# Kernel optimization log

Measured on AMD Instinct MI355X. Metric: run time of the kernel, lower is better.

Reference implementation:

```python
import jax, jax.numpy as jnp
from jax import lax

D_MODEL = 1024
BATCH = 8
SEQ = 2048
DEPTH = 2
DEC_BATCH = 32
DEC_SEQ = 64
PAST_LEN = 2048

CHUNK = 64
N_MIXERS = 2
N_GLA_LAYERS = (DEPTH + 1) // 2
N_FOX_LAYERS = DEPTH // 2

GLA_HEADS = 4
GLA_DK = D_MODEL // 2 // GLA_HEADS
GLA_DV = D_MODEL // GLA_HEADS
GLA_HK = GLA_HEADS * GLA_DK
GLA_HV = GLA_HEADS * GLA_DV
GLA_GATE_RANK = 16
GLA_GATE_TAU = 16.0
GLA_IN = 2 * GLA_HK + 2 * GLA_HV + GLA_GATE_RANK

FOX_HEADS = 16
FOX_HD = D_MODEL // FOX_HEADS
FOX_HW = FOX_HEADS * FOX_HD
FOX_IN = 3 * FOX_HW + FOX_HEADS
FOX_QBLOCK = 128
FOX_FORGET_BIAS_INIT = 3.0

D_FF = -(-8 * D_MODEL // (3 * 256)) * 256
EPS = 1e-6
MASK_VALUE = -1e30


def rmsnorm(x, g):
    xf = x.astype(jnp.float32)
    y = xf * lax.rsqrt(jnp.mean(xf * xf, axis=-1, keepdims=True) + EPS)
    return (y * g.astype(jnp.float32)).astype(x.dtype)


def swiglu(h, w_in, w_down):
    gu = h @ w_in
    gate, up = jnp.split(gu, [D_FF], axis=-1)
    return (jax.nn.silu(gate) * up) @ w_down


def gla_recurrence(q, k, v, g, s0):
    B, T = q.shape[:2]
    n = -(-T // CHUNK)
    pad = n * CHUNK - T

    def pad_t(a):
        return jnp.pad(a, ((0, 0), (0, pad), (0, 0), (0, 0)))

    def to_blocks(a):
        return a.reshape(B, n, CHUNK, a.shape[2], a.shape[3]).transpose(1, 0, 3, 2, 4)

    qc = to_blocks(pad_t(q)).astype(jnp.float32)
    kc = to_blocks(pad_t(k)).astype(jnp.float32)
    vc = to_blocks(pad_t(v)).astype(jnp.float32)
    gc = to_blocks(pad_t(g)).astype(jnp.float32)
    b = jnp.cumsum(gc, axis=3)
    b_last = b[:, :, :, -1:, :]
    qe = qc * jnp.exp(b) * (GLA_DK ** -0.5)
    ke = kc * jnp.exp(-b)
    kd = kc * jnp.exp(b_last - b)
    causal = jnp.tril(jnp.ones((CHUNK, CHUNK), dtype=bool))
    a = jnp.where(causal, jnp.einsum('nbhtd,nbhsd->nbhts', qe, ke), 0.0)
    o_intra = jnp.einsum('nbhts,nbhsv->nbhtv', a, vc)

    def step(s, xs):
        qe_c, kd_c, v_c, dec_c = xs
        o = jnp.einsum('bhtd,bhdv->bhtv', qe_c, s)
        s = s * dec_c[..., None] + jnp.einsum('bhsd,bhsv->bhdv', kd_c, v_c)
        return s, o

    s_fin, o_inter = lax.scan(step, s0.astype(jnp.float32),
                              (qe, kd, vc, jnp.exp(b_last[:, :, :, 0, :])))
    o = (o_intra + o_inter).transpose(1, 0, 3, 2, 4).reshape(B, n * CHUNK, GLA_HEADS, GLA_DV)[:, :T]
    return o.astype(q.dtype), s_fin.astype(s0.dtype)


def gla_mixer(h, s0, w_in, w_g2, b_g, norm_g, w_out):
    B, T, _ = h.shape
    proj = h @ w_in
    q, k, v, r, gl = jnp.split(proj, [GLA_HK, 2 * GLA_HK, 2 * GLA_HK + GLA_HV, 2 * GLA_HK + 2 * GLA_HV], axis=-1)
    q = q.reshape(B, T, GLA_HEADS, GLA_DK)
    k = k.reshape(B, T, GLA_HEADS, GLA_DK)
    v = v.reshape(B, T, GLA_HEADS, GLA_DV)
    g = (jax.nn.log_sigmoid((gl @ w_g2 + b_g).astype(jnp.float32)) / GLA_GATE_TAU)
    g = g.reshape(B, T, GLA_HEADS, GLA_DK)
    o, s = gla_recurrence(q, k, v, g, s0)
    o = rmsnorm(o, norm_g.reshape(GLA_HEADS, GLA_DV)).reshape(B, T, GLA_HV)
    return (o * jax.nn.silu(r)) @ w_out, s


def fox_attend(q, k, v, c_q, c_k, q_pos, k_pos):
    s = jnp.einsum('bqhd,bkhd->bhqk', q, k).astype(jnp.float32) * (FOX_HD ** -0.5)
    bias = c_q.transpose(0, 2, 1)[:, :, :, None] - c_k.transpose(0, 2, 1)[:, :, None, :]
    mask = k_pos[None, :] <= q_pos[:, None]
    p = jax.nn.softmax(jnp.where(mask, s + bias, MASK_VALUE), axis=-1)
    return jnp.einsum('bhqk,bkhd->bqhd', p.astype(v.dtype), v)


def fox_project(h, w_in, b_f):
    B, T, _ = h.shape
    proj = h @ w_in
    q, k, v, fl = jnp.split(proj, [FOX_HW, 2 * FOX_HW, 3 * FOX_HW], axis=-1)
    q = q.reshape(B, T, FOX_HEADS, FOX_HD)
    k = k.reshape(B, T, FOX_HEADS, FOX_HD)
    v = v.reshape(B, T, FOX_HEADS, FOX_HD)
    logf = jax.nn.log_sigmoid((fl + b_f).astype(jnp.float32))
    return q, k, v, logf


def fox_mixer_prompt(h, w_in, b_f, w_out):
    B, T, _ = h.shape
    q, k, v, logf = fox_project(h, w_in, b_f)
    c = jnp.cumsum(logf, axis=1)
    nb = T // FOX_QBLOCK
    qb = q.reshape(B, nb, FOX_QBLOCK, FOX_HEADS, FOX_HD).transpose(1, 0, 2, 3, 4)
    cb = c.reshape(B, nb, FOX_QBLOCK, FOX_HEADS).transpose(1, 0, 2, 3)
    pos = jnp.arange(T, dtype=jnp.int32)
    pb = pos.reshape(nb, FOX_QBLOCK)
    o = lax.map(lambda xs: fox_attend(xs[0], k, v, xs[1], c, xs[2], pos), (qb, cb, pb))
    o = o.transpose(1, 0, 2, 3, 4).reshape(B, T, FOX_HW)
    return o @ w_out, k, v, logf.astype(h.dtype)


def fox_mixer_sample(h, k_cache, v_cache, logf_cache, w_in, b_f, w_out):
    B, S, _ = h.shape
    P = k_cache.shape[1]
    q, k, v, logf = fox_project(h, w_in, b_f)
    k_all = jnp.concatenate([k_cache.astype(k.dtype), k], axis=1)
    v_all = jnp.concatenate([v_cache.astype(v.dtype), v], axis=1)
    c = jnp.cumsum(jnp.concatenate([logf_cache.astype(jnp.float32), logf], axis=1), axis=1)
    k_pos = jnp.arange(P + S, dtype=jnp.int32)
    q_pos = P + jnp.arange(S, dtype=jnp.int32)
    o = fox_attend(q, k_all, v_all, c[:, P:], c, q_pos, k_pos).reshape(B, S, FOX_HW)
    return o @ w_out, k, v, logf.astype(h.dtype)


def setup_inputs(seed: int = 0) -> dict:
    key = jax.random.key(seed)
    ks = jax.random.split(key, 24)
    nrm = lambda k, shape, scale: jax.random.normal(k, shape, jnp.float32) * scale
    return {
        "x_prompt": nrm(ks[0], (BATCH, SEQ, D_MODEL), 1.0),
        "x_sample": nrm(ks[1], (DEC_BATCH, DEC_SEQ, D_MODEL), 1.0),
        "state_gla": nrm(ks[2], (N_GLA_LAYERS, DEC_BATCH, GLA_HEADS, GLA_DK, GLA_DV), 0.5),
        "cache_fox_k": nrm(ks[3], (N_FOX_LAYERS, DEC_BATCH, PAST_LEN, FOX_HEADS, FOX_HD), 1.0),
        "cache_fox_v": nrm(ks[4], (N_FOX_LAYERS, DEC_BATCH, PAST_LEN, FOX_HEADS, FOX_HD), 1.0),
        "cache_fox_logf": jax.nn.log_sigmoid(FOX_FORGET_BIAS_INIT + nrm(ks[5], (N_FOX_LAYERS, DEC_BATCH, PAST_LEN, FOX_HEADS), 1.0)),
        "norm_mix": 1.0 + nrm(ks[6], (DEPTH, D_MODEL), 0.02),
        "gla_w_in": nrm(ks[7], (N_GLA_LAYERS, D_MODEL, GLA_IN), D_MODEL ** -0.5),
        "gla_w_g2": nrm(ks[8], (N_GLA_LAYERS, GLA_GATE_RANK, GLA_HK), GLA_GATE_RANK ** -0.5),
        "gla_b_g": nrm(ks[9], (N_GLA_LAYERS, GLA_HK), 0.1),
        "gla_norm": 1.0 + nrm(ks[10], (N_GLA_LAYERS, GLA_HV), 0.02),
        "gla_w_out": nrm(ks[11], (N_GLA_LAYERS, GLA_HV, D_MODEL), GLA_HV ** -0.5),
        "fox_w_in": nrm(ks[12], (N_FOX_LAYERS, D_MODEL, FOX_IN), D_MODEL ** -0.5),
        "fox_b_f": FOX_FORGET_BIAS_INIT + nrm(ks[13], (N_FOX_LAYERS, FOX_HEADS), 0.1),
        "fox_w_out": nrm(ks[14], (N_FOX_LAYERS, FOX_HW, D_MODEL), FOX_HW ** -0.5),
        "norm_ffn": 1.0 + nrm(ks[15], (DEPTH, D_MODEL), 0.02),
        "ffn_w_in": nrm(ks[16], (DEPTH, D_MODEL, 2 * D_FF), D_MODEL ** -0.5),
        "ffn_w_down": nrm(ks[17], (DEPTH, D_FF, D_MODEL), D_FF ** -0.5),
        "norm_final": 1.0 + nrm(ks[18], (D_MODEL,), 0.02),
    }


def reference(x_prompt, x_sample, state_gla, cache_fox_k, cache_fox_v, cache_fox_logf,
              norm_mix, gla_w_in, gla_w_g2, gla_b_g, gla_norm, gla_w_out,
              fox_w_in, fox_b_f, fox_w_out, norm_ffn, ffn_w_in, ffn_w_down, norm_final):
    xp, xs = x_prompt, x_sample
    gla_sp, gla_ss = [], []
    fox_kp, fox_vp, fox_fp, fox_ks, fox_vs, fox_fs = [], [], [], [], [], []
    for i in range(DEPTH):
        j = i // N_MIXERS
        hp = rmsnorm(xp, norm_mix[i])
        hs = rmsnorm(xs, norm_mix[i])
        if i % N_MIXERS == 0:
            s0 = jnp.zeros((xp.shape[0], GLA_HEADS, GLA_DK, GLA_DV), xp.dtype)
            op, sp = gla_mixer(hp, s0, gla_w_in[j], gla_w_g2[j], gla_b_g[j], gla_norm[j], gla_w_out[j])
            os_, ss = gla_mixer(hs, state_gla[j], gla_w_in[j], gla_w_g2[j], gla_b_g[j], gla_norm[j], gla_w_out[j])
            gla_sp.append(sp)
            gla_ss.append(ss)
        else:
            op, kp, vp, fp = fox_mixer_prompt(hp, fox_w_in[j], fox_b_f[j], fox_w_out[j])
            os_, ks_, vs_, fs_ = fox_mixer_sample(hs, cache_fox_k[j], cache_fox_v[j], cache_fox_logf[j],
                                                 fox_w_in[j], fox_b_f[j], fox_w_out[j])
            fox_kp.append(kp); fox_vp.append(vp); fox_fp.append(fp)
            fox_ks.append(ks_); fox_vs.append(vs_); fox_fs.append(fs_)
        xp = xp + op
        xs = xs + os_
        xp = xp + swiglu(rmsnorm(xp, norm_ffn[i]), ffn_w_in[i], ffn_w_down[i])
        xs = xs + swiglu(rmsnorm(xs, norm_ffn[i]), ffn_w_in[i], ffn_w_down[i])
    y_prompt = rmsnorm(xp, norm_final)
    y_sample = rmsnorm(xs, norm_final)
    gla_state_p = jnp.stack(gla_sp, axis=0)
    gla_state_s = jnp.stack(gla_ss, axis=0)
    fox_k_p = jnp.stack(fox_kp, axis=0)
    fox_v_p = jnp.stack(fox_vp, axis=0)
    fox_logf_p = jnp.stack(fox_fp, axis=0)
    fox_k_s = jnp.stack(fox_ks, axis=0)
    fox_v_s = jnp.stack(fox_vs, axis=0)
    fox_logf_s = jnp.stack(fox_fs, axis=0)
    return (y_prompt, y_sample, gla_state_p, fox_k_p, fox_v_p, fox_logf_p,
            gla_state_s, fox_k_s, fox_v_s, fox_logf_s)
```

## Files before the change

kernel.hip:

```cpp
#include <hip/hip_runtime.h>
#include <hip/hip_cooperative_groups.h>
#include <cstdio>
#include <cstdint>
#include <cmath>
namespace cg = cooperative_groups;
#define MK_MULTI 0
namespace pg8 {
#define PG8_LAS __attribute__((address_space(3)))
typedef unsigned short bf16_t;
typedef short bf16x8 __attribute__((ext_vector_type(8)));
typedef float f32x4 __attribute__((ext_vector_type(4)));
typedef unsigned u32x4 __attribute__((ext_vector_type(4)));
constexpr int BM = 256, BK = 64, HALF = 128, HTB = HALF * BK * 2  , STAGE_BYTES = 8 * HTB, NXCD = 8, WGM = 8;

__host__ __device__ __forceinline__ int lds_byte(int r, int c) { const int st = (r >> 4) * 2 + (c >> 5), rr = r & 15, cc = c & 31, ob = rr * 64 + cc * 2; return st * 1024 + (ob ^ (((ob >> 9) & 1) << 5)); }
__host__ __device__ __forceinline__ void stage_rc(int b, int& R, int& C) { const int st = b / 1024, sb = b % 1024, swz = sb ^ (((sb >> 9) & 1) << 5); R = (st >> 1) * 16 + swz / 64; C = (st & 1) * 32 + (swz % 64) / 2; }
__host__ __device__ __forceinline__ int perm32(int rho) { const int n = rho >> 4, i = rho & 15; return 8 * (i >> 2) + 4 * n + (i & 3); }

struct Unit { int pm, pn; };
struct Gemm { const bf16_t* A; const bf16_t* Bt; int M, N, K; };

struct StaticOrder {
    int nM, nN, nwg, G, c;
    __host__ __device__ void init(int M, int N, int G_, int c_) { nM = M / BM; nN = N / BM; nwg = nM * nN; G = G_; c = c_; }
// ... 216 lines not shown
__device__ __forceinline__ void xcd_barrier(const XcdBarrier& b) {
    asm volatile("s_waitcnt vmcnt(0)" ::: "memory");
    __syncthreads();
    if (threadIdx.x == 0) {
        unsigned* bar = b.bar;
        __builtin_amdgcn_s_waitcnt(0);
        unsigned nloc = b.st[0], nx = b.st[1];
        if (nloc == 0u) { xcd_barrier_complete(bar, b.x, nloc, nx); b.st[0] = nloc; b.st[1] = nx; }
        const unsigned old = xb_add(&bar[XB_XSUB(b.x)], 1u);
        const unsigned gen = old / nloc;
        if (old + 1u == (gen + 1u) * nloc) {
            __builtin_amdgcn_fence(__ATOMIC_RELEASE, "agent");
            asm volatile("s_waitcnt vmcnt(0)" ::: "memory");
            const unsigned og = xb_add(&bar[XB_TOP], 1u);
            const unsigned tg = og / nx;
            if (og + 1u == (tg + 1u) * nx) xb_add(&bar[XB_TOPGEN], 1u);
            else XB_SPIN(xb_ld(&bar[XB_TOPGEN]) == tg, bar);
            __builtin_amdgcn_fence(__ATOMIC_ACQUIRE, "agent");
            xb_add(&bar[XB_XGEN(b.x)], 1u);
            asm volatile("s_waitcnt vmcnt(0)" ::: "memory");
        } else {
            XB_SPIN(xb_ld(&bar[XB_XGEN(b.x)]) == gen, bar);
            __builtin_amdgcn_fence(__ATOMIC_ACQUIRE, "agent");
            asm volatile("s_waitcnt vmcnt(0)" ::: "memory");
        }
    }
    __syncthreads();
}

__device__ __forceinline__ void tr_item(const float* __restrict__ W, int K, int N, int nsrc0, bf16_t* WT, int drow0, const float* __restrict__ gain, LAS float* scr, int k0, int lane) {
    const int n = nsrc0 + (lane & 31);
    float wv_[32];
    const float* wp_ = W + (size_t)(k0 + (lane >> 5)) * N + ((n < N) ? n : 0);
#pragma unroll
    for (int i = 0; i < 32; ++i) wv_[i] = wp_[(size_t)(2 * i) * N];
#pragma unroll
    for (int i = 0; i < 32; ++i) {
        const int kk = 2 * i + (lane >> 5);
        float v = (n < N) ? wv_[i] : 0.f;
        if (gain) v *= gain[k0 + kk];
        scr[kk * 33 + (lane & 31)] = v;
    }
    asm volatile("s_waitcnt lgkmcnt(0)" ::: "memory");
    const int c = lane & 7;
#pragma unroll
    for (int j = 0; j < 4; ++j) {
        const int nn = (lane >> 3) + 8 * j; const LAS float* s = scr + (8 * c) * 33 + nn;
        u32x4 o; o.x = pk(s[0 * 33], s[1 * 33]); o.y = pk(s[2 * 33], s[3 * 33]); o.z = pk(s[4 * 33], s[5 * 33]); o.w = pk(s[6 * 33], s[7 * 33]);
        *(u32x4*)(WT + (size_t)(drow0 + nn) * K + k0 + 8 * c) = o;
    }
    asm volatile("s_waitcnt lgkmcnt(0)" ::: "memory");
}

__device__ __forceinline__ void p0_prologue(const Args& a, LAS unsigned char* lds, int vcu, int G) {
    const int tid = threadIdx.x, lane = tid & 63, wave = tid >> 6;
    LAS float* scr = (LAS float*)(lds + wave * 16384);
    const int gw = vcu * 8 + wave, NGW = G * 8;
    unsigned char* ws = a.ws;
    constexpr int I_IN = 16 * 104, I_OUT = 16 * 32, I_FI = 16 * 176, I_FD = 44 * 32;
    constexpr int NITEMS = 2 * I_IN + 2 * I_OUT + 2 * I_FI + 2 * I_FD;
    for (int it = gw; it < NITEMS; it += NGW) {
        int r = it;
        if (r < I_IN) { const int kb = r / 104, nb = r % 104; tr_item(a.in[I_GWIN], 1024, 3088, 32 * nb, (bf16_t*)(ws + WS_WGIN), 32 * nb, a.in[I_NMIX], scr, 64 * kb, lane); continue; } r -= I_IN;
        if (r < I_IN) { const int kb = r / 104, nb = r % 104; tr_item(a.in[I_FWIN], 1024, 3088, 32 * nb, (bf16_t*)(ws + WS_WFIN), 32 * nb, a.in[I_NMIX] + 1024, scr, 64 * kb, lane); continue; } r -= I_IN;
        if (r < I_OUT) { const int kb = r / 32, nb = r % 32; tr_item(a.in[I_GWOUT], 1024, 1024, 32 * nb, (bf16_t*)(ws + WS_WGOUT), 32 * nb, nullptr, scr, 64 * kb, lane); continue; } r -= I_OUT;
        if (r < I_OUT) { const int kb = r / 32, nb = r % 32; tr_item(a.in[I_FWOUT], 1024, 1024, 32 * nb, (bf16_t*)(ws + WS_WFOUT), 32 * nb, nullptr, scr, 64 * kb, lane); continue; } r -= I_OUT;
        if (r < 2 * I_FI) { const int li = r / I_FI; r -= li * I_FI; const int kb = r / 176, nb = r % 176, ns = 32 * nb, bj = ns / DFF, j = ns % DFF, drow = 256 * (j / 128) + 128 * bj + (j % 128);
            tr_item(a.in[I_FFIN] + (size_t)li * 1024 * 5632, 1024, 5632, ns, (bf16_t*)(ws + WS_WFFI + (size_t)li * 11 * MiB), drow, a.in[I_NFFN] + li * 1024, scr, 64 * kb, lane); continue; } r -= 2 * I_FI;
        { const int li = r / I_FD; r -= li * I_FD; const int kb = r / 32, nb = r % 32;
            tr_item(a.in[I_FFDN] + (size_t)li * DFF * 1024, DFF, 1024, 32 * nb, (bf16_t*)(ws + WS_WFFD + (size_t)li * 6 * MiB), 32 * nb, nullptr, scr, 64 * kb, lane); }
    }
    float* ss0 = (float*)(ws + WS_SS);
    bf16_t* XB = (bf16_t*)(ws + WS_XB);
    for (int m0 = gw; m0 < MT; m0 += 3 * NGW) {
        f32x4 v[3][4];
#pragma unroll
        for (int q = 0; q < 3; ++q) { const int m = m0 + q * NGW; if (m < MT) { const float* xr = (m < MP) ? a.in[I_XP] + (size_t)m * DM : a.in[I_XS] + (size_t)(m - MP) * DM;
#pragma unroll
            for (int j = 0; j < 4; ++j) v[q][j] = ((const f32x4*)xr)[lane + 64 * j]; } }
#pragma unroll
        for (int q = 0; q < 3; ++q) { const int m = m0 + q * NGW; if (m < MT) { float s = 0.f;
#pragma unroll
            for (int j = 0; j < 4; ++j) s += dot4(v[q][j]);
            s = wave_sum(s);
            if (lane == 0) ss0[m] = s;
#pragma unroll
            for (int j = 0; j < 4; ++j) { u32x2 o; o.x = pk(v[q][j][0], v[q][j][1]); o.y = pk(v[q][j][2], v[q][j][3]); ((u32x2*)(XB + (size_t)m * DM))[lane + 64 * j] = o; } } }
    }
}

__device__ __forceinline__ void p_final(const Args& a, int vcu, int G) {
    const int tid = threadIdx.x, lane = tid & 63, wave = tid >> 6;
    const int gw = vcu * 8 + wave, NGW = G * 8;
    const float* ss = (const float*)(a.ws + WS_SS + 4 * 131072);
    const float* XR = (const float*)(a.ws + WS_XR);
    const float* g = a.in[I_NFIN];
    f32x4 gv[4];
#pragma unroll
    for (int j = 0; j < 4; ++j) gv[j] = ((const f32x4*)g)[lane + 64 * j];
    for (int m0 = gw; m0 < MT; m0 += 3 * NGW) {
        f32x4 v[3][4]; float rs[3];
#pragma unroll
        for (int q = 0; q < 3; ++q) { const int m = m0 + q * NGW; if (m < MT) { rs[q] = rsqrtf(ss[m] * (1.f / DM) + EPS);
#pragma unroll
            for (int j = 0; j < 4; ++j) v[q][j] = ((const f32x4*)(XR + (size_t)m * DM))[lane + 64 * j]; } }
#pragma unroll
        for (int q = 0; q < 3; ++q) { const int m = m0 + q * NGW; if (m < MT) {
#pragma unroll
            for (int j = 0; j < 4; ++j) ((f32x4*)(a.out + O_Y + (size_t)m * DM))[lane + 64 * j] = v[q][j] * rs[q] * gv[j]; } }
    }
}

struct EpiGlaProj {
    static constexpr bool PERM = true, AFTER_DRAIN = false;
    const float* ss; bf16_t* proj; float* gl;
    __device__ __forceinline__ void operator()(const pg8::f32x4 (&acc)[2][2][4][2], const pg8::Unit& u, int wr, int wc, int fr, int fq) const {
        const int row0 = u.pm * 256 + wr * 64 + fr;
#pragma unroll
        for (int ai = 0; ai < 2; ++ai)
#pragma unroll
            for (int m = 0; m < 4; ++m) {
                const int row = row0 + ai * 128 + m * 16; const float rs = rsqrtf(ss[row] * (1.f / DM) + EPS);
                if (u.pn < 12) {
#pragma unroll
// ... 271 lines not shown
    }
}

template <int L, int C> __device__ __forceinline__ void cumsum_item(const float* src0, const float* src1, float* dst, LAS float* SEG, int hh, int seg) {
    float s = 0.f;
#pragma unroll 1
    for (int c0 = 0; c0 < L; c0 += C) { float v[C];
#pragma unroll
        for (int i = 0; i < C; ++i) { const int t = seg * L + c0 + i; v[i] = (t < 2048) ? src0[(unsigned)(t * 16 + hh)] : src1[(unsigned)((t - 2048) * 16 + hh)]; }
#pragma unroll
        for (int i = 0; i < C; ++i) s += v[i]; }
    SEG[seg * 16 + hh] = s;
    __syncthreads();
    float run = 0.f;
    for (int g = 0; g < seg; ++g) run += SEG[g * 16 + hh];
#pragma unroll 1
    for (int c0 = 0; c0 < L; c0 += C) { float v[C];
#pragma unroll
        for (int i = 0; i < C; ++i) { const int t = seg * L + c0 + i; v[i] = (t < 2048) ? src0[(unsigned)(t * 16 + hh)] : src1[(unsigned)((t - 2048) * 16 + hh)]; }
#pragma unroll
        for (int i = 0; i < C; ++i) { run += v[i]; dst[seg * L + c0 + i] = run; } }
    __syncthreads();
}
__device__ __forceinline__ void fox_cumsum(const Args& a, LAS unsigned char* lds, int vcu, int G) {
    const int tid = threadIdx.x, hh = tid & 15, seg = tid >> 4;
    LAS float* SEG = (LAS float*)lds;
    for (int it = vcu; it < 40; it += G) {
        const bool prompt = it < 8; const int b = prompt ? it : it - 8;
        const float* src0 = prompt ? a.out + O_FLP + (size_t)b * 2048 * 16 : a.in[I_CLF] + (size_t)b * 2048 * 16;
        const float* src1 = a.out + O_FLS + (size_t)b * 64 * 16;
        if (prompt) cumsum_item<64, 32>(src0, src1, (float*)(a.ws + WS_CP) + (size_t)(b * 16 + hh) * 2048, SEG, hh, seg);
        else cumsum_item<66, 22>(src0, src1, (float*)(a.ws + WS_CS) + (size_t)(b * 16 + hh) * 2112, SEG, hh, seg);
    }
}

constexpr int AT_KS = 72, AT_VS = 68, AT_BUF = 18432, AT_VOFF = 9216, AT_COFF = 17920;
struct TileRegs { u32x4 k0, k1, v0, v1; float ck; };

template <bool SAMPLE> __device__ __forceinline__ void attn_load(TileRegs& R, const Args& a, int b, int h, int t, const float* cbase, int tid) {
    const int kvl = tid >> 3, ch = tid & 7, kp = tid >> 4, c4 = tid & 15;
    if (SAMPLE && t < 32) {
        const float* kptr = a.in[I_CK] + (((size_t)b * 2048 + 64 * t + kvl) * 16 + h) * 64 + 8 * ch;
        R.k0 = *(const u32x4*)kptr; R.k1 = *(const u32x4*)(kptr + 4);
        const float* vptr = a.in[I_CV] + (((size_t)b * 2048 + 64 * t + 2 * kp) * 16 + h) * 64 + 4 * c4;
        R.v0 = *(const u32x4*)vptr; R.v1 = *(const u32x4*)(vptr + 1024);
    } else {
        const size_t rowbase = SAMPLE ? (size_t)(MP + b * 64) : (size_t)(b * 2048 + 64 * t);
        const bf16_t* qkv = (const bf16_t*)(a.ws + WS_PROJ);
        R.k0 = *(const u32x4*)(qkv + (rowbase + kvl) * NPJ + 1024 + h * 64 + 8 * ch);
        const bf16_t* vptr = qkv + (rowbase + 2 * kp) * NPJ + 2048 + h * 64 + 4 * c4;
        const u32x2 x0 = *(const u32x2*)vptr, x1 = *(const u32x2*)(vptr + NPJ);
        R.v0.x = x0.x; R.v0.y = x0.y; R.v1.x = x1.x; R.v1.y = x1.y;
    }
    if (tid < 64) R.ck = cbase[64 * t + tid] * LOG2E;
}
__device__ __forceinline__ void attn_store(const TileRegs& R, LAS unsigned char* buf, bool f32src, int tid) {
    const int kvl = tid >> 3, ch = tid & 7, kp = tid >> 4, c4 = tid & 15;
    LAS unsigned* VT32 = (LAS unsigned*)(buf + AT_VOFF);
    if (f32src) {
        u32x4 o; o.x = pk(__uint_as_float(R.k0.x), __uint_as_float(R.k0.y)); o.y = pk(__uint_as_float(R.k0.z), __uint_as_float(R.k0.w));
        o.z = pk(__uint_as_float(R.k1.x), __uint_as_float(R.k1.y)); o.w = pk(__uint_as_float(R.k1.z), __uint_as_float(R.k1.w));
        *(LAS u32x4*)(buf + (kvl * AT_KS + 8 * ch) * 2) = o;
#pragma unroll
        for (int i = 0; i < 4; ++i) VT32[(4 * c4 + i) * (AT_VS / 2) + kp] = pk(__uint_as_float(R.v0[i]), __uint_as_float(R.v1[i]));
    } else {
        *(LAS u32x4*)(buf + (kvl * AT_KS + 8 * ch) * 2) = R.k0;
        VT32[(4 * c4 + 0) * (AT_VS / 2) + kp] = (R.v0.x & 0xffffu) | (R.v1.x << 16);
        VT32[(4 * c4 + 1) * (AT_VS / 2) + kp] = (R.v0.x >> 16) | (R.v1.x & 0xffff0000u);
        VT32[(4 * c4 + 2) * (AT_VS / 2) + kp] = (R.v0.y & 0xffffu) | (R.v1.y << 16);
        VT32[(4 * c4 + 3) * (AT_VS / 2) + kp] = (R.v0.y >> 16) | (R.v1.y & 0xffff0000u);
    }
    if (tid < 64) { const float c = -R.ck; const unsigned h1 = f2bf(c); const float r1 = c - bf2f(h1); const unsigned h2 = f2bf(r1); const unsigned h3 = f2bf(r1 - bf2f(h2));
        u32x2 o; o.x = h1 | (h2 << 16); o.y = h3; ((LAS u32x2*)(buf + AT_COFF))[tid] = o; }
}

template <bool QLDS> __device__ __forceinline__ void attn_tile(const LAS unsigned char* buf, const bf16x8 (&qf)[4], const LAS bf16x8* qlds, float cq2, int qpos, int kv0, bool diag, float& mrun, float& lrun, f32x16 (&ot)[2], int l31, int hi) {
    const LAS bf16_t* Ks = (const LAS bf16_t*)buf; const LAS bf16_t* VTs = (const LAS bf16_t*)(buf + AT_VOFF); const LAS u32x2* CKs = (const LAS u32x2*)(buf + AT_COFF);
    f32x16 p0, p1;
#pragma unroll
    for (int r = 0; r < 16; ++r) { p0[r] = cq2; p1[r] = cq2; }
    {
        const u32x2 b0 = CKs[l31], b1 = CKs[32 + l31];
        const unsigned msk = hi ? 0u : 0xffffffffu;
        u32x4 x0; x0.x = b0.x & msk; x0.y = b0.y & msk; x0.z = 0u; x0.w = 0u;
        u32x4 x1; x1.x = b1.x & msk; x1.y = b1.y & msk; x1.z = 0u; x1.w = 0u;
        u32x4 qx; qx.x = 0x3F803F80u & msk; qx.y = 0x00003F80u & msk; qx.z = 0u; qx.w = 0u;
        p0 = MFMA32(__builtin_bit_cast(bf16x8, x0), __builtin_bit_cast(bf16x8, qx), p0); p1 = MFMA32(__builtin_bit_cast(bf16x8, x1), __builtin_bit_cast(bf16x8, qx), p1);
    }
#pragma unroll
    for (int ks = 0; ks < 4; ++ks) { const bf16x8 k0 = *(const LAS bf16x8*)(Ks + l31 * AT_KS + 16 * ks + 8 * hi), k1 = *(const LAS bf16x8*)(Ks + (32 + l31) * AT_KS + 16 * ks + 8 * hi);
        const bf16x8 qq = QLDS ? qlds[ks * 64] : qf[ks];
        p0 = MFMA32(k0, qq, p0); p1 = MFMA32(k1, qq, p1); }
    __builtin_amdgcn_sched_barrier(0);
    if (diag) {
        int qp = qpos - kv0; asm volatile("" : "+v"(qp));
#pragma unroll
        for (int r = 0; r < 16; ++r) { const int kv = crow(r, hi); if (kv > qp) p0[r] = -INFINITY; if (kv + 32 > qp) p1[r] = -INFINITY; }
    }
    float rm = fmaxf(p0[0], p1[0]);
#pragma unroll
    for (int r = 1; r < 16; ++r) rm = fmaxf(rm, fmaxf(p0[r], p1[r]));
    rm = fmaxf(rm, __shfl_xor(rm, 32));
    if (__all(rm < mrun - 40.f)) return;
    const float mn = fmaxf(mrun, rm);
    if (__any(mn > mrun)) {
        const float alpha = __builtin_amdgcn_exp2f(mrun - mn);
        lrun *= alpha;
#pragma unroll
        for (int r = 0; r < 16; ++r) { ot[0][r] *= alpha; ot[1][r] *= alpha; }
        mrun = mn;
    }
    float rs = 0.f;
#pragma unroll
    for (int r = 0; r < 16; ++r) { p0[r] = __builtin_amdgcn_exp2f(p0[r] - mrun); p1[r] = __builtin_amdgcn_exp2f(p1[r] - mrun); rs += p0[r] + p1[r]; }
    lrun += rs;
    bf16x8 pf[4];
    { u32x4 x; x.x = pk(p0[0], p0[1]); x.y = pk(p0[2], p0[3]); x.z = pk(p0[4], p0[5]); x.w = pk(p0[6], p0[7]); pf[0] = __builtin_bit_cast(bf16x8, x);
      x.x = pk(p0[8], p0[9]); x.y = pk(p0[10], p0[11]); x.z = pk(p0[12], p0[13]); x.w = pk(p0[14], p0[15]); pf[1] = __builtin_bit_cast(bf16x8, x);
      x.x = pk(p1[0], p1[1]); x.y = pk(p1[2], p1[3]); x.z = pk(p1[4], p1[5]); x.w = pk(p1[6], p1[7]); pf[2] = __builtin_bit_cast(bf16x8, x);
      x.x = pk(p1[8], p1[9]); x.y = pk(p1[10], p1[11]); x.z = pk(p1[12], p1[13]); x.w = pk(p1[14], p1[15]); pf[3] = __builtin_bit_cast(bf16x8, x); }
    __builtin_amdgcn_sched_barrier(0);
#pragma unroll
    for (int db = 0; db < 2; ++db)
#pragma unroll
        for (int ks = 0; ks < 4; ++ks) { const LAS bf16_t* vp = VTs + (32 * db + l31) * AT_VS + 16 * ks + 4 * hi;
            const u32x2 lo = *(const LAS u32x2*)vp, hh2 = *(const LAS u32x2*)(vp + 8);
            u32x4 x; x.x = lo.x; x.y = lo.y; x.z = hh2.x; x.w = hh2.y;
            ot[db] = MFMA32(__builtin_bit_cast(bf16x8, x), pf[ks], ot[db]); }
}

__device__ __forceinline__ void attn_unit_prompt(const Args& a, LAS unsigned char* lds, int b, int h, int qb) {
    int tid_ = threadIdx.x; asm volatile("" : "+v"(tid_));
    const int tid = tid_, lane = tid & 63, w = __builtin_amdgcn_readfirstlane(tid >> 6), l31 = lane & 31, hi = lane >> 5;
    const int NT = 4 * (qb + 1);
    const int qpos = 256 * qb + 32 * w + l31;
    const size_t qrow = (size_t)(b * 2048 + qpos);
    const float* cbase = (const float*)(a.ws + WS_CP) + (size_t)(b * 16 + h) * 2048;
    const bf16_t* qkv = (const bf16_t*)(a.ws + WS_PROJ);
    bf16x8 qf[4];
#pragma unroll
    for (int ks = 0; ks < 4; ++ks) qf[ks] = *(const bf16x8*)(qkv + qrow * NPJ + h * 64 + 16 * ks + 8 * hi);
    const float cq2 = cbase[qpos] * LOG2E;
    const int qmax_w = 256 * qb + 32 * w + 31;
    TileRegs R0, R1, R2;
    attn_load<false>(R0, a, b, h, NT - 1, cbase, tid); attn_load<false>(R1, a, b, h, NT - 2, cbase, tid); attn_load<false>(R2, a, b, h, NT - 3, cbase, tid);
    attn_store(R0, lds, false, tid);
    attn_load<false>(R0, a, b, h, NT - 4, cbase, tid);
    __syncthreads();
    float mrun = -INFINITY, lrun = 0.f;
    f32x16 ot[2]; ot[0] = f32x16{}; ot[1] = f32x16{};
#define PSTEP(tt, RR) do { if ((tt) < NT) { const int ti_ = NT - 1 - (tt); if (64 * ti_ <= qmax_w) attn_tile<false>(lds + ((tt) & 1) * AT_BUF, qf, nullptr, cq2, qpos, 64 * ti_, ti_ >= 4 * qb, mrun, lrun, ot, l31, hi); \
        if ((tt) + 1 < NT) { attn_store(RR, lds + (((tt) + 1) & 1) * AT_BUF, false, tid); if ((tt) + 4 < NT) attn_load<false>(RR, a, b, h, NT - 5 - (tt), cbase, tid); } \
        __syncthreads(); } } while (0)
#pragma unroll 1
    for (int t = 0; t < NT; t += 3) { PSTEP(t, R1); PSTEP(t + 1, R2); PSTEP(t + 2, R0); }
#undef PSTEP
    lrun += __shfl_xor(lrun, 32);
    const float inv = 1.f / lrun;
    bf16_t* og = (bf16_t*)(a.ws + WS_OG) + qrow * DM + h * 64;
#pragma unroll
    for (int db = 0; db < 2; ++db)
#pragma unroll
        for (int j = 0; j < 4; ++j) { u32x2 o; o.x = pk(ot[db][4 * j] * inv, ot[db][4 * j + 1] * inv); o.y = pk(ot[db][4 * j + 2] * inv, ot[db][4 * j + 3] * inv);
            *(u32x2*)(og + 32 * db + 8 * j + 4 * hi) = o; }
}

__device__ __forceinline__ void attn_unit_sample(const Args& a, LAS unsigned char* lds, int b, int h) {
    int tid_ = threadIdx.x; asm volatile("" : "+v"(tid_));
    const int tid = tid_, lane = tid & 63, w = __builtin_amdgcn_readfirstlane(tid >> 6), l31 = lane & 31, hi = lane >> 5;
    const bool active = w < 2;
    const int qpos = 2048 + 32 * (w & 1) + l31;
    const size_t qrow = (size_t)(MP + b * 64 + 32 * (w & 1) + l31);
    const float* cbase = (const float*)(a.ws + WS_CS) + (size_t)(b * 16 + h) * 2112;
    const bf16_t* qkv = (const bf16_t*)(a.ws + WS_PROJ);
    bf16x8 qf[4];
#pragma unroll
    for (int ks = 0; ks < 4; ++ks) qf[ks] = *(const bf16x8*)(qkv + qrow * NPJ + h * 64 + 16 * ks + 8 * hi);
    const float cq2 = cbase[qpos] * LOG2E;
    TileRegs R0, R1, R2;
    attn_load<true>(R0, a, b, h, 32, cbase, tid); attn_load<true>(R1, a, b, h, 31, cbase, tid); attn_load<true>(R2, a, b, h, 30, cbase, tid);
    attn_store(R0, lds, false, tid);
    attn_load<true>(R0, a, b, h, 29, cbase, tid);
    __syncthreads();
    float mrun = -INFINITY, lrun = 0.f;
    f32x16 ot[2]; ot[0] = f32x16{}; ot[1] = f32x16{};
#define SSTEP(tt, RR) do { if (active) attn_tile<false>(lds + ((tt) & 1) * AT_BUF, qf, nullptr, cq2, qpos, 64 * (32 - (tt)), (tt) == 0, mrun, lrun, ot, l31, hi); \
        if ((tt) + 1 < 33) { attn_store(RR, lds + (((tt) + 1) & 1) * AT_BUF, true, tid); if ((tt) + 4 < 33) attn_load<true>(RR, a, b, h, 28 - (tt), cbase, tid); } \
        __syncthreads(); } while (0)
#pragma unroll 1
    for (int t = 0; t < 33; t += 3) { SSTEP(t, R1); SSTEP(t + 1, R2); SSTEP(t + 2, R0); }
#undef SSTEP
    if (active) {
        lrun += __shfl_xor(lrun, 32);
        const float inv = 1.f / lrun;
        bf16_t* og = (bf16_t*)(a.ws + WS_OG) + qrow * DM + h * 64;
#pragma unroll
        for (int db = 0; db < 2; ++db)
#pragma unroll
            for (int j = 0; j < 4; ++j) { u32x2 o; o.x = pk(ot[db][4 * j] * inv, ot[db][4 * j + 1] * inv); o.y = pk(ot[db][4 * j + 2] * inv, ot[db][4 * j + 3] * inv);
                *(u32x2*)(og + 32 * db + 8 * j + 4 * hi) = o; }
    }
}

__device__ __forceinline__ void fox_attention(const Args& a, LAS unsigned char* lds, int vcu, int G) {
#pragma unroll 1
    for (int pass = 0; pass < 2; ++pass) {
        if ((pass ^ (vcu & 1)) == 0) {
#ifdef ATT_DUP_PROMPT
          for (int rep2_ = 0; rep2_ < 2; ++rep2_)
#endif
            if (G == 256) {
                const int bh = vcu >> 1, s0 = 2 * (vcu & 1);
#pragma unroll 1
                for (int i = 0; i < 4; ++i) attn_unit_prompt(a, lds, bh >> 4, bh & 15, (i & 1) ? s0 + (i >> 1) : 7 - s0 - (i >> 1));
            } else {
#pragma unroll 1
                for (int u = vcu; u < 1024; u += G) attn_unit_prompt(a, lds, (u & 127) >> 4, u & 15, 7 - (u >> 7));
            }
        } else {
#pragma unroll 1
            for (int u = vcu; u < 512; u += G) attn_unit_sample(a, lds, u >> 4, u & 15);
        }
    }
}

#ifndef PH_MASK
#define PH_MASK 0x7fff
#endif
#define IN(k) (((PH_MASK >> (k)) & 1) && a.ph_lo <= (k) && (k) < a.ph_hi)
#define SEAM(k) do { if (IN(k) && IN((k) + 1)) { if ((k) == 0) cg::this_grid().sync(); else xcd_barrier(xbar); } } while (0)
#ifndef DUP_MASK
#define DUP_MASK 0
#endif
#define REP(k) _Pragma("unroll 1") for (int rep_ = 0; rep_ < ((((DUP_MASK) >> (k)) & 1) ? 2 : 1); ++rep_)
#define REPSYNC(k) do { if ((((DUP_MASK) >> (k)) & 1)) xcd_barrier(xbar); } while (0)
template <int L> __device__ __forceinline__ void common_gemms(const Args& a, LAS unsigned char* lds, int G, int bx, const XcdBarrier& xbar) {
    unsigned char* ws = a.ws;
    float* SS = (float*)(ws + WS_SS);
    bf16_t* XB = (bf16_t*)(ws + WS_XB); float* XR = (float*)(ws + WS_XR); bf16_t* OG = (bf16_t*)(ws + WS_OG); bf16_t* ACT = (bf16_t*)(ws + WS_ACT);
    constexpr int po = L ? 11 : 5;
    if (IN(po)) { pg8::Gemm g{OG, (const bf16_t*)(ws + (L ? WS_WFOUT : WS_WGOUT)), MT, DM, DM}; pg8::StaticOrder S; S.init(MT, DM, G, bx);
        EpiResid E{L ? XR : a.in[I_XP], L ? XR + (size_t)MP * DM : a.in[I_XS], XR, XB, SS + (L ? 3 : 1) * 32768};
        pg8::gemm_phase<EpiResid, pg8::StaticOrder, true, true>(lds, g, S, E); }
    SEAM(po);
    if (IN(po + 1)) REP(po + 1) { pg8::Gemm g{XB, (const bf16_t*)(ws + WS_WFFI + (size_t)L * 11 * MiB), MT, 2 * DFF, DM}; pg8::StaticOrder S; S.init(MT, 2 * DFF, G, bx);
        EpiSwiglu E{SS + (L ? 3 : 1) * 32768, ACT}; pg8::gemm_phase<EpiSwiglu, pg8::StaticOrder, true, true>(lds, g, S, E); REPSYNC(po + 1); }
    SEAM(po + 1);
    if (IN(po + 2)) { pg8::Gemm g{ACT, (const bf16_t*)(ws + WS_WFFD + (size_t)L * 6 * MiB), MT, DM, DFF}; pg8::StaticOrder S; S.init(MT, DM, G, bx);
        EpiResid E{XR, XR + (size_t)MP * DM, XR, XB, SS + (L ? 4 : 2) * 32768};
        pg8::gemm_phase<EpiResid, pg8::StaticOrder, true, true>(lds, g, S, E); }
    SEAM(po + 2);
}
constexpr int NPH = 15;
__global__ void __launch_bounds__(512, 2) fwd(Args a) {
    extern __shared__ __attribute__((aligned(16))) unsigned char lds_raw[];
    LAS unsigned char* lds = (LAS unsigned char*)lds_raw;
    const int G = gridDim.x, bx = blockIdx.x;
    const int vcu = (G % 8 == 0) ? (bx % 8) * (G / 8) + bx / 8 : bx;
    unsigned char* ws = a.ws;
    float* SS = (float*)(ws + WS_SS);
    bf16_t* XB = (bf16_t*)(ws + WS_XB); bf16_t* PROJ = (bf16_t*)(ws + WS_PROJ);

    volatile LAS unsigned* MISC = (volatile LAS unsigned*)(lds + 131072);
    if (threadIdx.x < 64) MISC[threadIdx.x] = 0u;
    __syncthreads();
    XcdBarrier xbar; xbar.bar = (unsigned*)ws; xbar.x = 0; xbar.st = nullptr;
    if (a.ph_hi - a.ph_lo > 1) xbar = xcd_barrier_post((unsigned*)ws, MISC + 8);
    if (IN(0)) REP(0) { p0_prologue(a, lds, vcu, G); REPSYNC(0); }
    SEAM(0);
    if (IN(1)) { pg8::Gemm g{XB, (const bf16_t*)(ws + WS_WGIN), MT, NPROJ, DM}; pg8::StaticOrder S; S.init(MT, NPROJ, G, bx);
        EpiGlaProj E{SS, PROJ, (float*)(ws + WS_GL)}; pg8::gemm_phase<EpiGlaProj, pg8::StaticOrder, true, true>(lds, g, S, E); }
    SEAM(1);
    if (IN(2)) REP(2) {
#pragma unroll 1
        for (int it = vcu; it < 1152; it += G) gla_item<0>(a, lds, it >> 2, it & 3);
        REPSYNC(2); }
    SEAM(2);
    if (IN(3)) REP(3) { gla_scan(a, vcu, G); REPSYNC(3); }
    SEAM(3);
    if (IN(4)) REP(4) {
#pragma unroll 1
        for (int it = vcu; it < 1152; it += G) gla_item<1>(a, lds, it >> 2, it & 3);
        REPSYNC(4); }
    SEAM(4);
    common_gemms<0>(a, lds, G, bx, xbar);
    if (IN(8)) { pg8::Gemm g{XB, (const bf16_t*)(ws + WS_WFIN), MT, NPROJ, DM}; pg8::StaticOrder S; S.init(MT, NPROJ, G, bx);
        EpiFoxProj E{SS + 2 * 32768, PROJ, a.out, a.in[I_FBF]}; pg8::gemm_phase<EpiFoxProj, pg8::StaticOrder, true, true>(lds, g, S, E); }
    SEAM(8);
    if (IN(9)) REP(9) { fox_cumsum(a, lds, vcu, G); REPSYNC(9); }
    SEAM(9);
    if (IN(10)) REP(10) { fox_attention(a, lds, vcu, G); REPSYNC(10); }
    SEAM(10);
    common_gemms<1>(a, lds, G, bx, xbar);
#ifdef EXTRA_SYNCS
    for (int i_ = 0; i_ < EXTRA_SYNCS; ++i_) xcd_barrier(xbar);
#endif
// ... 33 lines not shown
```

Measured before the change: 1.791 ms.

## Defer layer-1 weight conversion into idle blocks and rework attention tile staging

Splits the weight transpose/convert prologue so that layer-1 (FoX) weights are converted by blocks left idle during the layer-0 output projection GEMM when the grid is 256 blocks. The point is to take that work off the critical prologue. Prompt attention now issues K/V loads with inline-asm global loads and explicit vmcnt waits, so loads for later tiles stay in flight while the current tile is computed. Sample attention moves load/store staging onto four dedicated waves that each handle twice as much data, leaving the two compute waves free of load work. The LOG2E scaling moves from load to store time. This adds register pressure and relies on hand-counted vmcnt values, and out-of-range tail tiles are clamped to tile 0 and loaded redundantly.

```diff
diff --git a/kernel.hip b/kernel.hip
--- a/kernel.hip
+++ b/kernel.hip
@@ -292,24 +292,28 @@
     asm volatile("s_waitcnt lgkmcnt(0)" ::: "memory");
 }
 
+__device__ __forceinline__ void convert_weights(const Args& a, LAS unsigned char* lds, int sel, int gw, int NGW) {
+    const int tid = threadIdx.x, lane = tid & 63, wave = tid >> 6;
+    LAS float* scr = (LAS float*)(lds + wave * 16384);
+    unsigned char* ws = a.ws;
+    constexpr int I_IN = 16 * 104, I_OUT = 16 * 32, I_FI = 16 * 176, I_FD = 44 * 32;
+    constexpr int NITEMS = I_IN + I_OUT + I_FI + I_FD;
+    for (int it = gw; it < NITEMS; it += NGW) {
+        int r = it;
+        if (r < I_IN) { const int kb = r / 104, nb = r % 104; tr_item(a.in[sel ? I_FWIN : I_GWIN], 1024, 3088, 32 * nb, (bf16_t*)(ws + (sel ? WS_WFIN : WS_WGIN)), 32 * nb, a.in[I_NMIX] + sel * 1024, scr, 64 * kb, lane); continue; } r -= I_IN;
+        if (r < I_OUT) { const int kb = r / 32, nb = r % 32; tr_item(a.in[sel ? I_FWOUT : I_GWOUT], 1024, 1024, 32 * nb, (bf16_t*)(ws + (sel ? WS_WFOUT : WS_WGOUT)), 32 * nb, nullptr, scr, 64 * kb, lane); continue; } r -= I_OUT;
+        if (r < I_FI) { const int kb = r / 176, nb = r % 176, ns = 32 * nb, bj = ns / DFF, j = ns % DFF, drow = 256 * (j / 128) + 128 * bj + (j % 128);
+            tr_item(a.in[I_FFIN] + (size_t)sel * 1024 * 5632, 1024, 5632, ns, (bf16_t*)(ws + WS_WFFI + (size_t)sel * 11 * MiB), drow, a.in[I_NFFN] + sel * 1024, scr, 64 * kb, lane); continue; } r -= I_FI;
+        { const int kb = r / 32, nb = r % 32;
+            tr_item(a.in[I_FFDN] + (size_t)sel * DFF * 1024, DFF, 1024, 32 * nb, (bf16_t*)(ws + WS_WFFD + (size_t)sel * 6 * MiB), 32 * nb, nullptr, scr, 64 * kb, lane); }
+    }
+}
 __device__ __forceinline__ void p0_prologue(const Args& a, LAS unsigned char* lds, int vcu, int G) {
     const int tid = threadIdx.x, lane = tid & 63, wave = tid >> 6;
-    LAS float* scr = (LAS float*)(lds + wave * 16384);
     const int gw = vcu * 8 + wave, NGW = G * 8;
     unsigned char* ws = a.ws;
-    constexpr int I_IN = 16 * 104, I_OUT = 16 * 32, I_FI = 16 * 176, I_FD = 44 * 32;
-    constexpr int NITEMS = 2 * I_IN + 2 * I_OUT + 2 * I_FI + 2 * I_FD;
-    for (int it = gw; it < NITEMS; it += NGW) {
-        int r = it;
-        if (r < I_IN) { const int kb = r / 104, nb = r % 104; tr_item(a.in[I_GWIN], 1024, 3088, 32 * nb, (bf16_t*)(ws + WS_WGIN), 32 * nb, a.in[I_NMIX], scr, 64 * kb, lane); continue; } r -= I_IN;
-        if (r < I_IN) { const int kb = r / 104, nb = r % 104; tr_item(a.in[I_FWIN], 1024, 3088, 32 * nb, (bf16_t*)(ws + WS_WFIN), 32 * nb, a.in[I_NMIX] + 1024, scr, 64 * kb, lane); continue; } r -= I_IN;
-        if (r < I_OUT) { const int kb = r / 32, nb = r % 32; tr_item(a.in[I_GWOUT], 1024, 1024, 32 * nb, (bf16_t*)(ws + WS_WGOUT), 32 * nb, nullptr, scr, 64 * kb, lane); continue; } r -= I_OUT;
-        if (r < I_OUT) { const int kb = r / 32, nb = r % 32; tr_item(a.in[I_FWOUT], 1024, 1024, 32 * nb, (bf16_t*)(ws + WS_WFOUT), 32 * nb, nullptr, scr, 64 * kb, lane); continue; } r -= I_OUT;
-        if (r < 2 * I_FI) { const int li = r / I_FI; r -= li * I_FI; const int kb = r / 176, nb = r % 176, ns = 32 * nb, bj = ns / DFF, j = ns % DFF, drow = 256 * (j / 128) + 128 * bj + (j % 128);
-            tr_item(a.in[I_FFIN] + (size_t)li * 1024 * 5632, 1024, 5632, ns, (bf16_t*)(ws + WS_WFFI + (size_t)li * 11 * MiB), drow, a.in[I_NFFN] + li * 1024, scr, 64 * kb, lane); continue; } r -= 2 * I_FI;
-        { const int li = r / I_FD; r -= li * I_FD; const int kb = r / 32, nb = r % 32;
-            tr_item(a.in[I_FFDN] + (size_t)li * DFF * 1024, DFF, 1024, 32 * nb, (bf16_t*)(ws + WS_WFFD + (size_t)li * 6 * MiB), 32 * nb, nullptr, scr, 64 * kb, lane); }
-    }
+    convert_weights(a, lds, 0, gw, NGW);
+    if (G != 256 || MK_MULTI) convert_weights(a, lds, 1, gw, NGW);
     float* ss0 = (float*)(ws + WS_SS);
     bf16_t* XB = (bf16_t*)(ws + WS_XB);
     for (int m0 = gw; m0 < MT; m0 += 3 * NGW) {
@@ -687,7 +691,7 @@
         const u32x2 x0 = *(const u32x2*)vptr, x1 = *(const u32x2*)(vptr + NPJ);
         R.v0.x = x0.x; R.v0.y = x0.y; R.v1.x = x1.x; R.v1.y = x1.y;
     }
-    if (tid < 64) R.ck = cbase[64 * t + tid] * LOG2E;
+    R.ck = cbase[64 * t + (tid & 63)];
 }
 __device__ __forceinline__ void attn_store(const TileRegs& R, LAS unsigned char* buf, bool f32src, int tid) {
     const int kvl = tid >> 3, ch = tid & 7, kp = tid >> 4, c4 = tid & 15;
@@ -705,7 +709,7 @@
         VT32[(4 * c4 + 2) * (AT_VS / 2) + kp] = (R.v0.y & 0xffffu) | (R.v1.y << 16);
         VT32[(4 * c4 + 3) * (AT_VS / 2) + kp] = (R.v0.y >> 16) | (R.v1.y & 0xffff0000u);
     }
-    if (tid < 64) { const float c = -R.ck; const unsigned h1 = f2bf(c); const float r1 = c - bf2f(h1); const unsigned h2 = f2bf(r1); const unsigned h3 = f2bf(r1 - bf2f(h2));
+    if (tid < 64) { const float c = -R.ck * LOG2E; const unsigned h1 = f2bf(c); const float r1 = c - bf2f(h1); const unsigned h2 = f2bf(r1); const unsigned h3 = f2bf(r1 - bf2f(h2));
         u32x2 o; o.x = h1 | (h2 << 16); o.y = h3; ((LAS u32x2*)(buf + AT_COFF))[tid] = o; }
 }
 
@@ -764,6 +768,31 @@
             ot[db] = MFMA32(__builtin_bit_cast(bf16x8, x), pf[ks], ot[db]); }
 }
 
+__device__ __forceinline__ void gld16(u32x4& d, const void* p) { asm volatile("global_load_dwordx4 %0, %1, off" : "=v"(d) : "v"(p)); }
+__device__ __forceinline__ void gld8(u32x2& d, const void* p) { asm volatile("global_load_dwordx2 %0, %1, off" : "=v"(d) : "v"(p)); }
+__device__ __forceinline__ void gld4(float& d, const void* p) { asm volatile("global_load_dword %0, %1, off" : "=v"(d) : "v"(p)); }
+struct PRegs { u32x4 k; u32x2 v0, v1; float ck; };
+__device__ __forceinline__ void pload_a(PRegs& R, const Args& a, int b, int h, int t, const float* cbase, int tid) {
+    const int kvl = tid >> 3, ch = tid & 7, kp = tid >> 4, c4 = tid & 15;
+    const size_t rowbase = (size_t)(b * 2048 + 64 * t);
+    const bf16_t* qkv = (const bf16_t*)(a.ws + WS_PROJ);
+    gld16(R.k, qkv + (rowbase + kvl) * NPJ + 1024 + h * 64 + 8 * ch);
+    const bf16_t* vptr = qkv + (rowbase + 2 * kp) * NPJ + 2048 + h * 64 + 4 * c4;
+    gld8(R.v0, vptr); gld8(R.v1, vptr + NPJ);
+    gld4(R.ck, cbase + 64 * t + (tid & 63));
+}
+#define WAIT_P(N, R) asm volatile("s_waitcnt vmcnt(" #N ")" : "+v"(R.k), "+v"(R.v0), "+v"(R.v1), "+v"(R.ck))
+__device__ __forceinline__ void pstore(const PRegs& R, LAS unsigned char* buf, int tid) {
+    const int kvl = tid >> 3, ch = tid & 7, kp = tid >> 4, c4 = tid & 15;
+    LAS unsigned* VT32 = (LAS unsigned*)(buf + AT_VOFF);
+    *(LAS u32x4*)(buf + (kvl * AT_KS + 8 * ch) * 2) = R.k;
+    VT32[(4 * c4 + 0) * (AT_VS / 2) + kp] = (R.v0.x & 0xffffu) | (R.v1.x << 16);
+    VT32[(4 * c4 + 1) * (AT_VS / 2) + kp] = (R.v0.x >> 16) | (R.v1.x & 0xffff0000u);
+    VT32[(4 * c4 + 2) * (AT_VS / 2) + kp] = (R.v0.y & 0xffffu) | (R.v1.y << 16);
+    VT32[(4 * c4 + 3) * (AT_VS / 2) + kp] = (R.v0.y >> 16) | (R.v1.y & 0xffff0000u);
+    if (tid < 64) { const float c = -R.ck * LOG2E; const unsigned h1 = f2bf(c); const float r1 = c - bf2f(h1); const unsigned h2 = f2bf(r1); const unsigned h3 = f2bf(r1 - bf2f(h2));
+        u32x2 o; o.x = h1 | (h2 << 16); o.y = h3; ((LAS u32x2*)(buf + AT_COFF))[tid] = o; }
+}
 __device__ __forceinline__ void attn_unit_prompt(const Args& a, LAS unsigned char* lds, int b, int h, int qb) {
     int tid_ = threadIdx.x; asm volatile("" : "+v"(tid_));
     const int tid = tid_, lane = tid & 63, w = __builtin_amdgcn_readfirstlane(tid >> 6), l31 = lane & 31, hi = lane >> 5;
@@ -777,19 +806,20 @@
     for (int ks = 0; ks < 4; ++ks) qf[ks] = *(const bf16x8*)(qkv + qrow * NPJ + h * 64 + 16 * ks + 8 * hi);
     const float cq2 = cbase[qpos] * LOG2E;
     const int qmax_w = 256 * qb + 32 * w + 31;
-    TileRegs R0, R1, R2;
-    attn_load<false>(R0, a, b, h, NT - 1, cbase, tid); attn_load<false>(R1, a, b, h, NT - 2, cbase, tid); attn_load<false>(R2, a, b, h, NT - 3, cbase, tid);
-    attn_store(R0, lds, false, tid);
-    attn_load<false>(R0, a, b, h, NT - 4, cbase, tid);
+    PRegs R0, R1, R2;
+    pload_a(R0, a, b, h, NT - 1, cbase, tid); pload_a(R1, a, b, h, NT - 2, cbase, tid); pload_a(R2, a, b, h, NT - 3, cbase, tid);
+    WAIT_P(8, R0); pstore(R0, lds, tid);
+    pload_a(R0, a, b, h, NT - 4, cbase, tid);
     __syncthreads();
     float mrun = -INFINITY, lrun = 0.f;
     f32x16 ot[2]; ot[0] = f32x16{}; ot[1] = f32x16{};
 #define PSTEP(tt, RR) do { if ((tt) < NT) { const int ti_ = NT - 1 - (tt); if (64 * ti_ <= qmax_w) attn_tile<false>(lds + ((tt) & 1) * AT_BUF, qf, nullptr, cq2, qpos, 64 * ti_, ti_ >= 4 * qb, mrun, lrun, ot, l31, hi); \
-        if ((tt) + 1 < NT) { attn_store(RR, lds + (((tt) + 1) & 1) * AT_BUF, false, tid); if ((tt) + 4 < NT) attn_load<false>(RR, a, b, h, NT - 5 - (tt), cbase, tid); } \
+        { WAIT_P(8, RR); pstore(RR, lds + (((tt) + 1) & 1) * AT_BUF, tid); pload_a(RR, a, b, h, (NT - 5 - (tt)) > 0 ? NT - 5 - (tt) : 0, cbase, tid); } \
         __syncthreads(); } } while (0)
 #pragma unroll 1
     for (int t = 0; t < NT; t += 3) { PSTEP(t, R1); PSTEP(t + 1, R2); PSTEP(t + 2, R0); }
 #undef PSTEP
+    WAIT_P(0, R0); WAIT_P(0, R1); WAIT_P(0, R2);
     lrun += __shfl_xor(lrun, 32);
     const float inv = 1.f / lrun;
     bf16_t* og = (bf16_t*)(a.ws + WS_OG) + qrow * DM + h * 64;
@@ -800,10 +830,68 @@
             *(u32x2*)(og + 32 * db + 8 * j + 4 * hi) = o; }
 }
 
+struct TileRegs2 { u32x4 k[4], v[4]; float ck; };
+__device__ __forceinline__ void sload2(TileRegs2& R, const Args& a, int b, int h, int t, const float* cbase, int st) {
+#pragma unroll
+    for (int q = 0; q < 2; ++q) {
+        const int item = st + 256 * q, kvl = item >> 3, ch = item & 7, kp = item >> 4, c4 = item & 15;
+        if (t < 32) {
+            const float* kptr = a.in[I_CK] + (((size_t)b * 2048 + 64 * t + kvl) * 16 + h) * 64 + 8 * ch;
+            R.k[2 * q] = *(const u32x4*)kptr; R.k[2 * q + 1] = *(const u32x4*)(kptr + 4);
+            const float* vptr = a.in[I_CV] + (((size_t)b * 2048 + 64 * t + 2 * kp) * 16 + h) * 64 + 4 * c4;
+            R.v[2 * q] = *(const u32x4*)vptr; R.v[2 * q + 1] = *(const u32x4*)(vptr + 1024);
+        } else {
+            const size_t rowbase = (size_t)(MP + b * 64);
+            const bf16_t* qkv = (const bf16_t*)(a.ws + WS_PROJ);
+            R.k[2 * q] = *(const u32x4*)(qkv + (rowbase + kvl) * NPJ + 1024 + h * 64 + 8 * ch);
+            const bf16_t* vptr = qkv + (rowbase + 2 * kp) * NPJ + 2048 + h * 64 + 4 * c4;
+            const u32x2 x0 = *(const u32x2*)vptr, x1 = *(const u32x2*)(vptr + NPJ);
+            R.v[2 * q].x = x0.x; R.v[2 * q].y = x0.y; R.v[2 * q + 1].x = x1.x; R.v[2 * q + 1].y = x1.y;
+        }
+    }
+    R.ck = cbase[64 * t + (st & 63)];
+}
+__device__ __forceinline__ void sload2a(TileRegs2& R, const Args& a, int b, int h, int t, const float* cbase, int st) {
+#pragma unroll
+    for (int q = 0; q < 2; ++q) {
+        const int item = st + 256 * q, kvl = item >> 3, ch = item & 7, kp = item >> 4, c4 = item & 15;
+        const float* kptr = a.in[I_CK] + (((size_t)b * 2048 + 64 * t + kvl) * 16 + h) * 64 + 8 * ch;
+        gld16(R.k[2 * q], kptr); gld16(R.k[2 * q + 1], kptr + 4);
+        const float* vptr = a.in[I_CV] + (((size_t)b * 2048 + 64 * t + 2 * kp) * 16 + h) * 64 + 4 * c4;
+        gld16(R.v[2 * q], vptr); gld16(R.v[2 * q + 1], vptr + 1024);
+    }
+    gld4(R.ck, cbase + 64 * t + (st & 63));
+}
+#define WAIT_R2(N, R) asm volatile("s_waitcnt vmcnt(" #N ")" : "+v"(R.k[0]), "+v"(R.k[1]), "+v"(R.k[2]), "+v"(R.k[3]), "+v"(R.v[0]), "+v"(R.v[1]), "+v"(R.v[2]), "+v"(R.v[3]), "+v"(R.ck))
+__device__ __forceinline__ void sstore2(const TileRegs2& R, LAS unsigned char* buf, bool f32src, int st) {
+    LAS unsigned* VT32 = (LAS unsigned*)(buf + AT_VOFF);
+#pragma unroll
+    for (int q = 0; q < 2; ++q) {
+        const int item = st + 256 * q, kvl = item >> 3, ch = item & 7, kp = item >> 4, c4 = item & 15;
+        if (f32src) {
+            const u32x4 k0 = R.k[2 * q], k1 = R.k[2 * q + 1];
+            u32x4 o; o.x = pk(__uint_as_float(k0.x), __uint_as_float(k0.y)); o.y = pk(__uint_as_float(k0.z), __uint_as_float(k0.w));
+            o.z = pk(__uint_as_float(k1.x), __uint_as_float(k1.y)); o.w = pk(__uint_as_float(k1.z), __uint_as_float(k1.w));
+            *(LAS u32x4*)(buf + (kvl * AT_KS + 8 * ch) * 2) = o;
+#pragma unroll
+            for (int i = 0; i < 4; ++i) VT32[(4 * c4 + i) * (AT_VS / 2) + kp] = pk(__uint_as_float(R.v[2 * q][i]), __uint_as_float(R.v[2 * q + 1][i]));
+        } else {
+            *(LAS u32x4*)(buf + (kvl * AT_KS + 8 * ch) * 2) = R.k[2 * q];
+            const u32x4 v0 = R.v[2 * q], v1 = R.v[2 * q + 1];
+            VT32[(4 * c4 + 0) * (AT_VS / 2) + kp] = (v0.x & 0xffffu) | (v1.x << 16);
+            VT32[(4 * c4 + 1) * (AT_VS / 2) + kp] = (v0.x >> 16) | (v1.x & 0xffff0000u);
+            VT32[(4 * c4 + 2) * (AT_VS / 2) + kp] = (v0.y & 0xffffu) | (v1.y << 16);
+            VT32[(4 * c4 + 3) * (AT_VS / 2) + kp] = (v0.y >> 16) | (v1.y & 0xffff0000u);
+        }
+    }
+    if (st < 64) { const float c = -R.ck * LOG2E; const unsigned h1 = f2bf(c); const float r1 = c - bf2f(h1); const unsigned h2 = f2bf(r1); const unsigned h3 = f2bf(r1 - bf2f(h2));
+        u32x2 o; o.x = h1 | (h2 << 16); o.y = h3; ((LAS u32x2*)(buf + AT_COFF))[st] = o; }
+}
 __device__ __forceinline__ void attn_unit_sample(const Args& a, LAS unsigned char* lds, int b, int h) {
     int tid_ = threadIdx.x; asm volatile("" : "+v"(tid_));
     const int tid = tid_, lane = tid & 63, w = __builtin_amdgcn_readfirstlane(tid >> 6), l31 = lane & 31, hi = lane >> 5;
-    const bool active = w < 2;
+    const bool active = w < 2, stager = (w >= 2 && w < 6);
+    const int st = tid - 128;
     const int qpos = 2048 + 32 * (w & 1) + l31;
     const size_t qrow = (size_t)(MP + b * 64 + 32 * (w & 1) + l31);
     const float* cbase = (const float*)(a.ws + WS_CS) + (size_t)(b * 16 + h) * 2112;
@@ -812,19 +900,20 @@
 #pragma unroll
     for (int ks = 0; ks < 4; ++ks) qf[ks] = *(const bf16x8*)(qkv + qrow * NPJ + h * 64 + 16 * ks + 8 * hi);
     const float cq2 = cbase[qpos] * LOG2E;
-    TileRegs R0, R1, R2;
-    attn_load<true>(R0, a, b, h, 32, cbase, tid); attn_load<true>(R1, a, b, h, 31, cbase, tid); attn_load<true>(R2, a, b, h, 30, cbase, tid);
-    attn_store(R0, lds, false, tid);
-    attn_load<true>(R0, a, b, h, 29, cbase, tid);
+    TileRegs2 R0, R1, R2;
+    if (stager) { sload2(R0, a, b, h, 32, cbase, st); sload2a(R1, a, b, h, 31, cbase, st); sload2a(R2, a, b, h, 30, cbase, st);
+        sstore2(R0, lds, false, st);
+        sload2a(R0, a, b, h, 29, cbase, st); }
     __syncthreads();
     float mrun = -INFINITY, lrun = 0.f;
     f32x16 ot[2]; ot[0] = f32x16{}; ot[1] = f32x16{};
 #define SSTEP(tt, RR) do { if (active) attn_tile<false>(lds + ((tt) & 1) * AT_BUF, qf, nullptr, cq2, qpos, 64 * (32 - (tt)), (tt) == 0, mrun, lrun, ot, l31, hi); \
-        if ((tt) + 1 < 33) { attn_store(RR, lds + (((tt) + 1) & 1) * AT_BUF, true, tid); if ((tt) + 4 < 33) attn_load<true>(RR, a, b, h, 28 - (tt), cbase, tid); } \
+        if (stager) { WAIT_R2(18, RR); sstore2(RR, lds + (((tt) + 1) & 1) * AT_BUF, true, st); sload2a(RR, a, b, h, (28 - (tt)) > 0 ? 28 - (tt) : 0, cbase, st); } \
         __syncthreads(); } while (0)
 #pragma unroll 1
     for (int t = 0; t < 33; t += 3) { SSTEP(t, R1); SSTEP(t + 1, R2); SSTEP(t + 2, R0); }
 #undef SSTEP
+    if (stager) { WAIT_R2(0, R0); WAIT_R2(0, R1); WAIT_R2(0, R2); }
     if (active) {
         lrun += __shfl_xor(lrun, 32);
         const float inv = 1.f / lrun;
@@ -876,7 +965,8 @@
     constexpr int po = L ? 11 : 5;
     if (IN(po)) { pg8::Gemm g{OG, (const bf16_t*)(ws + (L ? WS_WFOUT : WS_WGOUT)), MT, DM, DM}; pg8::StaticOrder S; S.init(MT, DM, G, bx);
         EpiResid E{L ? XR : a.in[I_XP], L ? XR + (size_t)MP * DM : a.in[I_XS], XR, XB, SS + (L ? 3 : 1) * 32768};
-        pg8::gemm_phase<EpiResid, pg8::StaticOrder, true, true>(lds, g, S, E); }
+        pg8::gemm_phase<EpiResid, pg8::StaticOrder, true, true>(lds, g, S, E);
+        if (L == 0 && G == 256 && !MK_MULTI && bx >= 32) convert_weights(a, lds, 1, (bx - 32) * 8 + (int)(threadIdx.x >> 6), 224 * 8); }
     SEAM(po);
     if (IN(po + 1)) REP(po + 1) { pg8::Gemm g{XB, (const bf16_t*)(ws + WS_WFFI + (size_t)L * 11 * MiB), MT, 2 * DFF, DM}; pg8::StaticOrder S; S.init(MT, 2 * DFF, G, bx);
         EpiSwiglu E{SS + (L ? 3 : 1) * 32768, ACT}; pg8::gemm_phase<EpiSwiglu, pg8::StaticOrder, true, true>(lds, g, S, E); REPSYNC(po + 1); }
```

New measurement: 1.761 ms. Within noise of the previous version (-1.7%).
